# Performance work log

Hardware: AMD Instinct MI355X
Metric: run time of the kernel (lower is better)

## Reference

```python
import math, functools
import jax, jax.numpy as jnp
from jax import lax

D_MODEL = 1024
BATCH = 4
SEQ = 8192
DEPTH = 2

GRID_W = 64
CTX_LEN = 256
HEAD_DIM = 64
N_FREQ = HEAD_DIM // 4
ROPE_THETA = 10000.0
Q_BLOCK = 128
A_HEADS = 8
A_KV_HEADS = 2
LRU_WIDTH = 512
LRU_BLOCKS = 8
LRU_BW = LRU_WIDTH // LRU_BLOCKS
CONV_WIDTH = 4
LRU_C = 8.0
C_HEADS = 4
C_VDIM = 2 * HEAD_DIM
N_BRANCH = 3
BRANCH_W = 512
N_EXPERTS = 16
EC_FACTOR = 2
D_EXPERT = 2752
DN_ALPHA = (2 * DEPTH) ** 0.25
DN_BETA = (8 * DEPTH) ** -0.25
LN_EPS = 1e-5
RMS_EPS = 1e-6

A_Q = A_HEADS * HEAD_DIM
A_KV = A_KV_HEADS * HEAD_DIM
C_QK = C_HEADS * 2 * HEAD_DIM
C_V = C_HEADS * C_VDIM
SPLITS = (A_Q, A_KV, A_KV, LRU_WIDTH, LRU_WIDTH, C_QK, C_QK, C_V, N_BRANCH * D_MODEL)
SPLIT_IDX = tuple(sum(SPLITS[:i + 1]) for i in range(len(SPLITS) - 1))
D_IN = sum(SPLITS)


def layer_norm(x, g, b):
    xf = x.astype(jnp.float32)
    mu = jnp.mean(xf, -1, keepdims=True)
    var = jnp.mean(jnp.square(xf - mu), -1, keepdims=True)
    return ((xf - mu) * lax.rsqrt(var + LN_EPS)).astype(x.dtype) * g + b


def rms_norm(x, g):
    xf = x.astype(jnp.float32)
    return (xf * lax.rsqrt(jnp.mean(jnp.square(xf), -1, keepdims=True) + RMS_EPS)).astype(x.dtype) * g


def rope_tables(seq, dtype):
    rows = seq // GRID_W
    row = jnp.repeat(jnp.arange(rows, dtype=jnp.int32), GRID_W)
    col = jnp.tile(jnp.arange(GRID_W, dtype=jnp.int32), rows)
    inv = ROPE_THETA ** (-jnp.arange(N_FREQ, dtype=jnp.float32) / N_FREQ)
    ang = jnp.stack([row, col], -1).astype(jnp.float32)[..., None] * inv
    return jnp.cos(ang).astype(dtype), jnp.sin(ang).astype(dtype)


def apply_rope(x, cos, sin):
    b, s, h, _ = x.shape
    xr = x.reshape(b, s, h, 2, 2, N_FREQ)
    x1, x2 = xr[..., 0, :], xr[..., 1, :]
    cs, sn = cos[None, :, None], sin[None, :, None]
    out = jnp.stack([x1 * cs - x2 * sn, x2 * cs + x1 * sn], axis=-2)
    return out.reshape(x.shape)


def gqa_chunk(q, k, v):
    s = jnp.einsum("bqkgd,bnkd->bkgqn", q, k).astype(jnp.float32)
    p = jax.nn.softmax(s, axis=-1).astype(v.dtype)
    return jnp.einsum("bkgqn,bnkd->bqkgd", p, v)


def diff_chunk(q, k, v, lam):
    s = jnp.einsum("bqhjd,bnhjd->bhjqn", q, k).astype(jnp.float32)
    p = jax.nn.softmax(s, axis=-1)
    a = (p[:, :, 0] - lam * p[:, :, 1]).astype(v.dtype)
    return jnp.einsum("bhqn,bnhe->bqhe", a, v)


def blockwise(chunk_fn, q, *kv):
    b, s = q.shape[:2]
    qb = jnp.moveaxis(q.reshape((b, s // Q_BLOCK, Q_BLOCK) + q.shape[2:]), 1, 0)
    o = lax.map(lambda qi: chunk_fn(qi, *kv), qb)
    o = jnp.moveaxis(o, 0, 1)
    return o.reshape((b, s) + o.shape[3:])


def depthwise_conv(x, w, bias):
    left = CONV_WIDTH // 2
    y = lax.conv_general_dilated(
        x, w[:, None, :], window_strides=(1,), padding=[(left, CONV_WIDTH - 1 - left)],
        dimension_numbers=("NWC", "WIO", "NWC"), feature_group_count=x.shape[-1])
    return y + bias


def lru_gates(u, w_a, b_a, w_x, b_x, lam):
    ub = u.reshape(u.shape[:-1] + (LRU_BLOCKS, LRU_BW))
    r = jax.nn.sigmoid(jnp.einsum("btgi,gij->btgj", ub, w_a).reshape(u.shape) + b_a)
    i = jax.nn.sigmoid(jnp.einsum("btgi,gij->btgj", ub, w_x).reshape(u.shape) + b_x)
    log_a = -LRU_C * r.astype(jnp.float32) * jax.nn.softplus(-lam.astype(jnp.float32))
    a = jnp.exp(log_a)
    bterm = jnp.sqrt(-jnp.expm1(2.0 * log_a)) * (i * u).astype(jnp.float32)
    return a, bterm


def linear_scan(a, b, h0, reverse):
    if reverse:
        a, b = jnp.flip(a, 1), jnp.flip(b, 1)
    comb = lambda l, r: (l[0] * r[0], r[0] * l[1] + r[1])
    acum, hz = lax.associative_scan(comb, (a, b), axis=1)
    h = hz + acum * h0[:, None, :]
    return jnp.flip(h, 1) if reverse else h


def rglru(x, xc, conv_w, conv_b, w_a, b_a, w_x, b_x, lam, need_ctx):
    u = depthwise_conv(x, conv_w, conv_b)
    uc = depthwise_conv(xc, conv_w, conv_b)
    h0 = jnp.zeros((x.shape[0], x.shape[-1]), jnp.float32)
    hs_l, hs_c = [], []
    for d, rev in ((0, False), (1, True)):
        a_c, b_c = lru_gates(uc, w_a[d], b_a[d], w_x[d], b_x[d], lam[d])
        h_c = linear_scan(a_c, b_c, h0, rev)
        a_l, b_l = lru_gates(u, w_a[d], b_a[d], w_x[d], b_x[d], lam[d])
        hs_l.append(linear_scan(a_l, b_l, h_c[:, 0] if rev else h_c[:, -1], rev))
        hs_c.append(h_c)
    y = (hs_l[0] + hs_l[1]).astype(x.dtype)
    yc = (hs_c[0] + hs_c[1]).astype(x.dtype) if need_ctx else None
    return y, yc


def diff_post(y, g, lam_init):
    y = rms_norm(y, g) * (1.0 - lam_init)
    return y.reshape(y.shape[:2] + (-1,))


def merge_branches(ya, yb, yc, gm, w_branch, w_out):
    br = jnp.stack([ya, yb, yc], axis=-2)
    p = jnp.einsum("btni,nid->btnd", br, w_branch)
    gates = jax.nn.sigmoid(gm.reshape(gm.shape[:-1] + (N_BRANCH, D_MODEL)))
    return jnp.sum(gates * p, axis=-2) @ w_out


def token_mixer(h, hc, cos, sin, w_in, a_q_norm, a_k_norm, conv_w, conv_b, lw_a, lb_a, lw_x, lb_x,
                llam, diff_lambda, diff_subln, w_branch, w_out, lam_init, need_ctx):
    b, s, _ = h.shape
    lc = hc.shape[1]
    grp = A_HEADS // A_KV_HEADS
    scale = HEAD_DIM ** -0.5
    qa, ka, va, xb, gb, qc, kc, vc, gm = jnp.split(h @ w_in, SPLIT_IDX, axis=-1)
    qa_c, ka_c, va_c, xb_c, gb_c, qc_c, kc_c, vc_c, gm_c = jnp.split(hc @ w_in, SPLIT_IDX, axis=-1)

    qa = apply_rope(rms_norm(qa.reshape(b, s, A_HEADS, HEAD_DIM), a_q_norm), cos, sin) * scale
    ka = apply_rope(rms_norm(ka.reshape(b, s, A_KV_HEADS, HEAD_DIM), a_k_norm), cos, sin)
    ka_c = rms_norm(ka_c.reshape(b, lc, A_KV_HEADS, HEAD_DIM), a_k_norm)
    va_c = va_c.reshape(b, lc, A_KV_HEADS, HEAD_DIM)
    ka_all = jnp.concatenate([ka_c, ka], axis=1)
    va_all = jnp.concatenate([va_c, va.reshape(b, s, A_KV_HEADS, HEAD_DIM)], axis=1)
    ya = blockwise(gqa_chunk, qa.reshape(b, s, A_KV_HEADS, grp, HEAD_DIM), ka_all, va_all)
    ya = ya.reshape(b, s, A_Q)

    hb, hb_c = rglru(xb, xb_c, conv_w, conv_b, lw_a, lb_a, lw_x, lb_x, llam, need_ctx)
    yb = hb * jax.nn.gelu(gb)

    lq1, lk1, lq2, lk2 = diff_lambda.astype(jnp.float32)
    lam = jnp.exp(jnp.sum(lq1 * lk1)) - jnp.exp(jnp.sum(lq2 * lk2)) + lam_init
    qc = apply_rope(qc.reshape(b, s, 2 * C_HEADS, HEAD_DIM), cos, sin).reshape(b, s, C_HEADS, 2, HEAD_DIM) * scale
    kc = apply_rope(kc.reshape(b, s, 2 * C_HEADS, HEAD_DIM), cos, sin).reshape(b, s, C_HEADS, 2, HEAD_DIM)
    kc_c = kc_c.reshape(b, lc, C_HEADS, 2, HEAD_DIM)
    vc_c = vc_c.reshape(b, lc, C_HEADS, C_VDIM)
    kc_all = jnp.concatenate([kc_c, kc], axis=1)
    vc_all = jnp.concatenate([vc_c, vc.reshape(b, s, C_HEADS, C_VDIM)], axis=1)
    yc = diff_post(blockwise(functools.partial(diff_chunk, lam=lam), qc, kc_all, vc_all), diff_subln, lam_init)

    o = merge_branches(ya, yb, yc, gm, w_branch, w_out)
    if not need_ctx:
        return o, None

    qa_c = rms_norm(qa_c.reshape(b, lc, A_HEADS, HEAD_DIM), a_q_norm) * scale
    ya_c = gqa_chunk(qa_c.reshape(b, lc, A_KV_HEADS, grp, HEAD_DIM), ka_c, va_c).reshape(b, lc, A_Q)
    yb_c = hb_c * jax.nn.gelu(gb_c)
    qc_c = qc_c.reshape(b, lc, C_HEADS, 2, HEAD_DIM) * scale
    yc_c = diff_post(diff_chunk(qc_c, kc_c, vc_c, lam), diff_subln, lam_init)
    oc = merge_branches(ya_c, yb_c, yc_c, gm_c, w_branch, w_out)
    return o, oc


def expert_choice(h, w_router, w_gate, w_up, w_down):
    b, n, d = h.shape
    cap = EC_FACTOR * n // N_EXPERTS
    aff = jax.nn.softmax((h @ w_router).astype(jnp.float32), axis=-1)
    vals, idx = lax.top_k(jnp.swapaxes(aff, 1, 2), cap)
    flat_idx = idx.reshape(b, -1)
    xg = jax.vmap(lambda hb, ib: hb[ib])(h, flat_idx).reshape(b, N_EXPERTS, cap, d)
    act = jax.nn.silu(jnp.einsum("becd,edf->becf", xg, w_gate)) * jnp.einsum("becd,edf->becf", xg, w_up)
    out = jnp.einsum("becf,efd->becd", act, w_down) * vals[..., None].astype(h.dtype)
    return jax.vmap(lambda ob, ib: jnp.zeros((n, d), h.dtype).at[ib].add(ob))(out.reshape(b, -1, d), flat_idx)


def setup_inputs(seed: int = 0) -> dict:
    key = jax.random.key(seed)
    ks = jax.random.split(key, 32)
    L, D, E, F = DEPTH, D_MODEL, N_EXPERTS, D_EXPERT
    nrm = lambda k, shape, sd: jax.random.normal(k, shape, jnp.float32) * sd
    u = jax.random.uniform(ks[13], (L, 2, LRU_WIDTH), jnp.float32, 0.9, 0.999)
    a = u ** (1.0 / LRU_C)
    return {
        "x": nrm(ks[0], (BATCH, SEQ, D), 1.0),
        "c": nrm(ks[1], (BATCH, D), 1.0),
        "ctx": nrm(ks[2], (BATCH, CTX_LEN, D), 1.0),
        "c_ctx": nrm(ks[3], (D,), 1.0),
        "w_ada": nrm(ks[4], (L, D, 6 * D), 0.5 * D ** -0.5),
        "b_ada": nrm(ks[5], (L, 6 * D), 0.02),
        "w_in": nrm(ks[6], (L, D, D_IN), D ** -0.5),
        "a_q_norm": 1.0 + nrm(ks[7], (L, HEAD_DIM), 0.02),
        "a_k_norm": 1.0 + nrm(ks[8], (L, HEAD_DIM), 0.02),
        "lru_conv_w": nrm(ks[9], (L, CONV_WIDTH, LRU_WIDTH), CONV_WIDTH ** -0.5),
        "lru_conv_b": nrm(ks[10], (L, LRU_WIDTH), 0.02),
        "lru_w_a": nrm(ks[11], (L, 2, LRU_BLOCKS, LRU_BW, LRU_BW), LRU_BW ** -0.5),
        "lru_b_a": nrm(ks[12], (L, 2, LRU_WIDTH), 0.02),
        "lru_w_x": nrm(ks[14], (L, 2, LRU_BLOCKS, LRU_BW, LRU_BW), LRU_BW ** -0.5),
        "lru_b_x": nrm(ks[15], (L, 2, LRU_WIDTH), 0.02),
        "lru_lambda": jnp.log(a) - jnp.log1p(-a),
        "diff_lambda": nrm(ks[16], (L, 4, HEAD_DIM), 0.1),
        "diff_subln": 1.0 + nrm(ks[17], (L, C_VDIM), 0.02),
        "w_branch": nrm(ks[18], (L, N_BRANCH, BRANCH_W, D), BRANCH_W ** -0.5 * DN_BETA),
        "w_out": nrm(ks[19], (L, D, D), D ** -0.5 * DN_BETA),
        "ln1_g": 1.0 + nrm(ks[20], (L, D), 0.02),
        "ln1_b": nrm(ks[21], (L, D), 0.02),
        "w_router": nrm(ks[22], (L, D, E), D ** -0.5),
        "w_gate": nrm(ks[23], (L, E, D, F), D ** -0.5),
        "w_up": nrm(ks[24], (L, E, D, F), D ** -0.5),
        "w_down": nrm(ks[25], (L, E, F, D), F ** -0.5 * DN_BETA),
        "ln2_g": 1.0 + nrm(ks[26], (L, D), 0.02),
# ... rest of the reference not shown
```

## Files before the change

### kernel.hip

```cpp
#include <hip/hip_runtime.h>
#include <hip/hip_bf16.h>
#include <cstdio>
#include <cstdint>
#include <cmath>

#ifndef MK_PER_PHASE
#define MK_PER_PHASE 0
#endif

constexpr int D = 1024, NB = 4, SEQ = 8192, CTX = 256, DEPTH = 2;
constexpr int T = NB * SEQ;
constexpr int TC = NB * CTX;
constexpr int R = T + TC;
constexpr int KVL = CTX + SEQ;
constexpr int DIN = 6400;
constexpr int NE = 16, FF = 2752, FFP = 2816, CAP = 1024, CAPC = 32;
constexpr int EROWS = 4352;
constexpr int MROWS = NE * EROWS;
constexpr float LN_EPS = 1e-5f, RMS_EPS = 1e-6f;
constexpr float DN_ALPHA = 1.41421356237309515f;
constexpr float WSC_GU = 32.0f, WSC_D = 128.0f;
constexpr float C2 = 0.125f * 1.4426950408889634f;

constexpr size_t al256(size_t x) { return (x + 255) & ~(size_t)255; }
// ... 641 lines not shown
    VRD(3); SBAR(); GAPA(C0=__builtin_amdgcn_mfma_f32_32x32x16_bf16(kf[6],qr[3],C0,0,0,0),   P1[10],P1[11],P1[12],P1[13], pw3[0]=PKW(P1,8), pw3[1]=PKW(P1,10), pw3); \
    VRD(7); SBAR(); GAPA(C1=__builtin_amdgcn_mfma_f32_32x32x16_bf16(kf[7],qr[3],C1,0,0,0),   P1[14],P1[15],0.f,0.f,       pw3[2]=PKW(P1,12),pw3[3]=PKW(P1,14), pw3); \
    l_reg+=sacc; \
    if(GK){DMA_K((t)+3,sl_cur);} if(GV){DMA_V((t)+1,sl_next);} \
    CMASK(C0,C1,t); \
    if constexpr(!NOMAX){ float a=MX3(C0[0],C0[1],C1[0]),b=MX3(C0[2],C0[3],C1[1]); a=MX3(a,C1[2],C1[3]); \
      _Pragma("unroll") for(int r=4;r<16;r+=4){a=MX3(a,C0[r],C0[r+1]);b=MX3(b,C0[r+2],C0[r+3]);a=MX3(a,C1[r],C1[r+1]);b=MX3(b,C1[r+2],C1[r+3]);} \
      float rm=__builtin_fmaxf(a,b); { auto rr=__builtin_amdgcn_permlane32_swap(__float_as_uint(rm),__float_as_uint(rm),false,false); rm=__builtin_fmaxf(__uint_as_float(rr[0]),__uint_as_float(rr[1])); } \
      resc=false; \
      if(__builtin_expect(__any(rm>(float)THRL),0)){ const float dl=__builtin_fmaxf(rm,0.f); mhat+=dl; \
        _Pragma("unroll") for(int r=0;r<16;++r){C0[r]-=dl;C1[r]-=dl;} \
        _Pragma("unroll") for(int r=0;r<16;++r)negm[r]=-mhat; asm volatile("":"+v"(negm)); \
        const float f=__builtin_amdgcn_exp2f(-dl); l_reg*=f; if(hi==0)wsf[r32]=f; resc=true; } } \
    SBAR(); \
    GAPB(o[0]=__builtin_amdgcn_mfma_f32_32x32x16_bf16(PAF(0),VFR(0),o[0],0,0,0), C0,0); \
    GAPB(o[1]=__builtin_amdgcn_mfma_f32_32x32x16_bf16(PAF(0),VFR(4),o[1],0,0,0), C0,4); \
    KRD(GL,0); GAPB(o[0]=__builtin_amdgcn_mfma_f32_32x32x16_bf16(PAF(1),VFR(1),o[0],0,0,0), C0,8); \
    KRD(GL,1); GAPB(o[1]=__builtin_amdgcn_mfma_f32_32x32x16_bf16(PAF(1),VFR(5),o[1],0,0,0), C0,12); \
    KRD(GL,2); GAPB(o[0]=__builtin_amdgcn_mfma_f32_32x32x16_bf16(PAF(2),VFR(2),o[0],0,0,0), C1,0); \
    KRD(GL,3); GAPB(o[1]=__builtin_amdgcn_mfma_f32_32x32x16_bf16(PAF(2),VFR(6),o[1],0,0,0), C1,4); \
    GAPB(o[0]=__builtin_amdgcn_mfma_f32_32x32x16_bf16(PAF(3),VFR(3),o[0],0,0,0), C1,8); \
    GAPB(o[1]=__builtin_amdgcn_mfma_f32_32x32x16_bf16(PAF(3),VFR(7),o[1],0,0,0), C1,12); \
    }while(0)
  int t=1;
  #undef CMASK
  #define CMASK(P0,P1,t) do{}while(0)
  for(;t+5<NT;t+=2){
    STEP(pB0,pB1,pA0,pA1,t,true,true,true);     WAIT_BAR(2); RESC(); ROT();
    STEP(pA0,pA1,pB0,pB1,t+1,true,true,true);   WAIT_BAR(2); RESC(); ROT();
  }
  #undef CMASK
  #define CMASK(P0,P1,t) do{}while(0)
  #define ENDW(tt) do{ if((tt)+3<NT){WAIT_BAR(2);} else if((tt)+2<NT){WAIT_BAR(1);} else {WAIT_BAR(0);} }while(0)
  for(;t+1<NT;t+=2){
    STEP(pB0,pB1,pA0,pA1,t,(t+3<NT),(t+1<NT),(t+1<NT));       ENDW(t);   RESC(); ROT();
    STEP(pA0,pA1,pB0,pB1,t+1,(t+4<NT),(t+2<NT),(t+2<NT));     ENDW(t+1); RESC(); ROT();
  }
  STEP(pB0,pB1,pA0,pA1,NT-1,false,false,false); RESC();
  { float sacc=pB0[0]+pB0[1]; _Pragma("unroll") for(int r=2;r<16;++r)sacc+=pB0[r]; _Pragma("unroll") for(int r=0;r<16;++r)sacc+=pB1[r]; l_reg+=sacc;
    pw0=(u32x4){PKW(pB0,0),PKW(pB0,2),PKW(pB0,4),PKW(pB0,6)};pw1=(u32x4){PKW(pB0,8),PKW(pB0,10),PKW(pB0,12),PKW(pB0,14)};pw2=(u32x4){PKW(pB1,0),PKW(pB1,2),PKW(pB1,4),PKW(pB1,6)};pw3=(u32x4){PKW(pB1,8),PKW(pB1,10),PKW(pB1,12),PKW(pB1,14)};
    SBAR(); pv(o,vb0+sl_cur,PAF(0),PAF(1),PAF(2),PAF(3)); }
  #undef PKW
  #undef PAF
  #undef VFR
  #undef PIN
  #undef MX3
  #undef GAPA
  #undef GAPB
  #undef EX
  #undef VRD
  #undef KRD
  #undef STEP
  #undef ENDW
  {auto rr=__builtin_amdgcn_permlane32_swap(__float_as_uint(l_reg),__float_as_uint(l_reg),false,false);l_reg=__uint_as_float(rr[0])+__uint_as_float(rr[1]);}
  if(hi==0)wsf[32+r32]=l_reg;asm volatile("s_waitcnt lgkmcnt(0)":::"memory");
  float rli[16];
  #pragma unroll
  for(int r=0;r<16;++r)rli[r]=__builtin_amdgcn_rcpf(wsf[32+crow(r,hi)]);
  bf16*Ow=Ou+(long)(wid*QBLK)*op;
  { bf16*stg=(bf16*)(shm+LDS_OST)+wid*2048;
    #pragma unroll
    for(int r=0;r<16;++r){const int orow=crow(r,hi);
      #pragma unroll
      for(int d0=0;d0<2;++d0)stg[orow*64+d0*32+r32]=__float2bfloat16(o[d0][r]*rli[r]);}
    asm volatile("s_waitcnt lgkmcnt(0)":::"memory");
    #pragma unroll
    for(int i=0;i<4;++i){const int row=i*8+(lane>>3),ch=lane&7; const u32x4 v=*(const u32x4*)(stg+row*64+ch*8); ATTN_STORE16(Ow+(long)row*op+ch*8,v);} }
  asm volatile("s_waitcnt lgkmcnt(0)\n\ts_barrier":::"memory");
  #undef DMA_K
  #undef DMA_V
  #undef CMASK
  #undef START
  #undef RESC
  #undef ROT
}

constexpr int U2_K=0, U2_V=4*SLOTB, U2_WS=8*SLOTB, U2_OST=U2_WS+NW*64*4;
__device__ __forceinline__ void attn_unit2(const bf16*Qu,int qp,const bf16*__restrict__ Kh,int kp,const bf16*__restrict__ Vh,int vp,bf16*Ou,int op,int NT,char*shm,int tid_in){
  int tid_=tid_in; asm volatile("":"+v"(tid_));
  const int tid=tid_,lane=tid&63,r32=lane&31,hi=lane>>5; const int wid=__builtin_amdgcn_readfirstlane(tid>>6);
  const bf16*Qw=Qu+(long)(wid*64)*qp;
  const unsigned lds0=(unsigned)(uintptr_t)shm;
  float*wsf=(float*)(shm+U2_WS)+wid*64;
  const bf16*ksrc=Kh+(long)lane*kp+wid*8;
  const bf16*vsrc=Vh+(long)(16*(wid&3)+(lane>>2))*vp+(wid>>2)*32+(lane&3)*8;
  const unsigned kdst=lds0+U2_K+wid*1024, vdst=lds0+U2_V+wid*1024;
  #define DMA_K(t,slot) glds16(ksrc+(long)(t)*KVBLK*kp,(unsigned)__builtin_amdgcn_readfirstlane(kdst+(slot)))
  #define DMA_V(t,slot) glds16(vsrc+(long)(t)*KVBLK*vp,(unsigned)__builtin_amdgcn_readfirstlane(vdst+(slot)))
  const lds_cptr shm3=(lds_cptr)shm; const lds_cptr kp0=shm3+U2_K+hi*1024+r32*16; const lds_cptr vp0=shm3+U2_V+((lane>>4)&1)*32+(lane&3)*8+(4*hi+((lane&15)>>2))*64;
  DMA_K(0,0);DMA_V(0,0);DMA_K(1,SLOTB);DMA_V(1,SLOTB);DMA_K(2,2*SLOTB);DMA_V(2,2*SLOTB);
  bf16x8 qa[4],qb[4];
  #pragma unroll
  for(int d0=0;d0<4;++d0){qa[d0]=*reinterpret_cast<const bf16x8*>(&Qw[(long)r32*qp+d0*16+hi*8]);qb[d0]=*reinterpret_cast<const bf16x8*>(&Qw[(long)(32+r32)*qp+d0*16+hi*8]);}
  float la=0.f,lb=0.f; f32x16 oa[2],ob[2]; oa[0]=f32x16{};oa[1]=f32x16{};ob[0]=f32x16{};ob[1]=f32x16{};
  asm volatile("s_waitcnt vmcnt(0) lgkmcnt(0)\n\ts_barrier":::"memory");
  int sl_cur=0,sl_n1=SLOTB,sl_n3=3*SLOTB;
  bf16x8 kf[8]; kload8(kf,kp0);
  f32x16 a0,a1,b0,b1; const f32x16 z16=f32x16{}; u32x4 pa[4],pb[4];
  #define MF(k,q,c) __builtin_amdgcn_mfma_f32_32x32x16_bf16(k,q,c,0,0,0)
  #define X4(P,B) do{ P[B]=__builtin_amdgcn_exp2f(P[B]); P[B+1]=__builtin_amdgcn_exp2f(P[B+1]); P[B+2]=__builtin_amdgcn_exp2f(P[B+2]); P[B+3]=__builtin_amdgcn_exp2f(P[B+3]); asm volatile("":"+v"(P)); SBAR(); }while(0)
  #define SP4(SUM,P,B,PW,H) do{ SUM+=P[B]; SUM+=P[B+1]; SUM+=P[B+2]; SUM+=P[B+3]; asm volatile("":"+v"(SUM)); PW[(H)*2]=cvtpk_s(P[B],P[B+1]); PW[(H)*2+1]=cvtpk_s(P[B+2],P[B+3]); asm volatile("":"+v"(PW)); SBAR(); }while(0)
  #pragma unroll
  for(int d0=0;d0<4;++d0){ a0=MF(kf[2*d0],qa[d0],d0==0?z16:a0); a1=MF(kf[2*d0+1],qa[d0],d0==0?z16:a1); }
  #pragma unroll
  for(int r=0;r<16;++r){a0[r]=__builtin_amdgcn_exp2f(a0[r]);a1[r]=__builtin_amdgcn_exp2f(a1[r]);}
  for(int t=0;t<NT;++t){
    if(t>0){ if(t+2<NT) asm volatile("s_waitcnt vmcnt(2) lgkmcnt(0)\n\ts_barrier":::"memory"); else asm volatile("s_waitcnt vmcnt(0) lgkmcnt(0)\n\ts_barrier":::"memory"); }
    if(t+3<NT){DMA_K(t+3,sl_n3);DMA_V(t+3,sl_n3);}
    const bool nx=t+1<NT; const lds_cptr vq=vp0+sl_cur; s16x4 vlo[8],vhi[8]; float sa=0.f,sb=0.f;
    #define VLD() do{ _Pragma("unroll") for(int i=0;i<8;++i){ vlo[i]=vtr(vq+((i>>2)*4096+(i&3)*1024)); vhi[i]=vtr(vq+((i>>2)*4096+(i&3)*1024+512)); } }while(0)
    #define VF(i) (bf16x8){vlo[i][0],vlo[i][1],vlo[i][2],vlo[i][3],vhi[i][0],vhi[i][1],vhi[i][2],vhi[i][3]}
    b0=MF(kf[0],qb[0],z16); SP4(sa,a0,0,pa[0],0);  b1=MF(kf[1],qb[0],z16); SP4(sa,a0,4,pa[0],1);
    b0=MF(kf[2],qb[1],b0);  SP4(sa,a0,8,pa[1],0);  b1=MF(kf[3],qb[1],b1);  SP4(sa,a0,12,pa[1],1);
    b0=MF(kf[4],qb[2],b0);  SP4(sa,a1,0,pa[2],0);  b1=MF(kf[5],qb[2],b1);  SP4(sa,a1,4,pa[2],1);
    b0=MF(kf[6],qb[3],b0);  SP4(sa,a1,8,pa[3],0);  b1=MF(kf[7],qb[3],b1);  SP4(sa,a1,12,pa[3],1);
    la+=sa;
    VLD(); if(nx) kload8(kf,kp0+sl_n1);
    #define PVA(ks,d0) oa[d0]=MF(__builtin_bit_cast(bf16x8,pa[ks]),VF((ks)+4*(d0)),oa[d0])
    #define PVB(ks,d0) ob[d0]=MF(__builtin_bit_cast(bf16x8,pb[ks]),VF((ks)+4*(d0)),ob[d0])
    PVA(0,0); X4(b0,0); PVA(0,1); X4(b0,4); PVA(1,0); X4(b0,8); PVA(1,1); X4(b0,12);
    PVA(2,0); X4(b1,0); PVA(2,1); X4(b1,4); PVA(3,0); X4(b1,8); PVA(3,1); X4(b1,12);
    if(nx){ a0=MF(kf[0],qa[0],z16); } SP4(sb,b0,0,pb[0],0);  if(nx){ a1=MF(kf[1],qa[0],z16); } SP4(sb,b0,4,pb[0],1);
    if(nx){ a0=MF(kf[2],qa[1],a0); }  SP4(sb,b0,8,pb[1],0);  if(nx){ a1=MF(kf[3],qa[1],a1); }  SP4(sb,b0,12,pb[1],1);
    if(nx){ a0=MF(kf[4],qa[2],a0); }  SP4(sb,b1,0,pb[2],0);  if(nx){ a1=MF(kf[5],qa[2],a1); }  SP4(sb,b1,4,pb[2],1);
    if(nx){ a0=MF(kf[6],qa[3],a0); }  SP4(sb,b1,8,pb[3],0);  if(nx){ a1=MF(kf[7],qa[3],a1); }  SP4(sb,b1,12,pb[3],1);
    lb+=sb;
    VLD(); SBAR();
    PVB(0,0); if(nx) X4(a0,0); PVB(0,1); if(nx) X4(a0,4); PVB(1,0); if(nx) X4(a0,8); PVB(1,1); if(nx) X4(a0,12);
    PVB(2,0); if(nx) X4(a1,0); PVB(2,1); if(nx) X4(a1,4); PVB(3,0); if(nx) X4(a1,8); PVB(3,1); if(nx) X4(a1,12);
    SBAR();
    #undef VLD
    #undef VF
    #undef PVA
    #undef PVB
    sl_cur=(sl_cur==3*SLOTB)?0:sl_cur+SLOTB; sl_n1=(sl_n1==3*SLOTB)?0:sl_n1+SLOTB; sl_n3=(sl_n3==3*SLOTB)?0:sl_n3+SLOTB;
  }
  #undef MF
  #undef X4
  #undef SP4
  bf16*stg=(bf16*)(shm+U2_OST)+wid*2048;
  #pragma unroll
  for(int blk=0;blk<2;++blk){ float l_reg=blk?lb:la; const f32x16 o0=blk?ob[0]:oa[0], o1=blk?ob[1]:oa[1];
    {auto rr=__builtin_amdgcn_permlane32_swap(__float_as_uint(l_reg),__float_as_uint(l_reg),false,false);l_reg=__uint_as_float(rr[0])+__uint_as_float(rr[1]);}
    if(hi==0)wsf[32+r32]=l_reg;asm volatile("s_waitcnt lgkmcnt(0)":::"memory");
    float rli[16];
    #pragma unroll
    for(int r=0;r<16;++r)rli[r]=__builtin_amdgcn_rcpf(wsf[32+crow(r,hi)]);
    #pragma unroll
    for(int r=0;r<16;++r){const int orow=crow(r,hi); stg[orow*64+r32]=__float2bfloat16(o0[r]*rli[r]); stg[orow*64+32+r32]=__float2bfloat16(o1[r]*rli[r]);}
    asm volatile("s_waitcnt lgkmcnt(0)":::"memory");
    bf16*Ow=Ou+(long)(wid*64+blk*32)*op;
    #pragma unroll
    for(int i=0;i<4;++i){const int row=i*8+(lane>>3),ch=lane&7; const u32x4 v=*(const u32x4*)(stg+row*64+ch*8); ATTN_STORE16(Ow+(long)row*op+ch*8,v);}
    asm volatile("s_waitcnt lgkmcnt(0)":::"memory"); }
  asm volatile("s_waitcnt lgkmcnt(0)\n\ts_barrier":::"memory");
  #undef DMA_K
  #undef DMA_V
}
constexpr int V2_LDS_K=0, V2_LDS_V=3*8192, V2_LDS_WS=V2_LDS_V+3*16384, V2_LDS_OST=V2_LDS_WS+NW*64*4, V2_LDS_BYTES=V2_LDS_OST+NW*4096;
__device__ __forceinline__ void qkt0(f32x16&p0,f32x16&p1,const char*Kslot,const bf16x8*qr,int r32,int hi){
  const char*kb=Kslot+hi*1024+r32*16; const f32x16 z=f32x16{};
  #pragma unroll
  for(int d0=0;d0<4;++d0){
    const bf16x8 b0=*reinterpret_cast<const bf16x8*>(kb+d0*2048);
    const bf16x8 b1=*reinterpret_cast<const bf16x8*>(kb+d0*2048+512);
    if(d0==0){p0=__builtin_amdgcn_mfma_f32_32x32x16_bf16(b0,qr[0],z,0,0,0);p1=__builtin_amdgcn_mfma_f32_32x32x16_bf16(b1,qr[0],z,0,0,0);}
    else{p0=__builtin_amdgcn_mfma_f32_32x32x16_bf16(b0,qr[d0],p0,0,0,0);p1=__builtin_amdgcn_mfma_f32_32x32x16_bf16(b1,qr[d0],p1,0,0,0);}}
}
__device__ __forceinline__ void pv4(f32x16*o,int vb,bf16x8 pa0,bf16x8 pa1,bf16x8 pa2,bf16x8 pa3){
  #pragma unroll
  for(int d0=0;d0<4;++d0){s16x4 lo[4],hi[4];
    #pragma unroll
    for(int ks=0;ks<4;++ks){
      asm volatile("ds_read_b64_tr_b16 %0,%1 offset:%c2":"=&v"(lo[ks]):"v"(vb),"i"(d0*4096+ks*1024):"memory");
      asm volatile("ds_read_b64_tr_b16 %0,%1 offset:%c2":"=&v"(hi[ks]):"v"(vb),"i"(d0*4096+ks*1024+512):"memory");}
    asm volatile("s_waitcnt lgkmcnt(0)":::"memory");SBAR();
    #define PK(k) (bf16x8){lo[k][0],lo[k][1],lo[k][2],lo[k][3],hi[k][0],hi[k][1],hi[k][2],hi[k][3]}
    o[d0]=__builtin_amdgcn_mfma_f32_32x32x16_bf16(pa0,PK(0),o[d0],0,0,0);
    o[d0]=__builtin_amdgcn_mfma_f32_32x32x16_bf16(pa1,PK(1),o[d0],0,0,0);
    o[d0]=__builtin_amdgcn_mfma_f32_32x32x16_bf16(pa2,PK(2),o[d0],0,0,0);
// ... 70 lines not shown
      _Pragma("unroll") for(int r=4;r<16;r+=4){a=MX3(a,C0[r],C0[r+1]);b=MX3(b,C0[r+2],C0[r+3]);a=MX3(a,C1[r],C1[r+1]);b=MX3(b,C1[r+2],C1[r+3]);} \
      float rm=__builtin_fmaxf(a,b); { auto rr=__builtin_amdgcn_permlane32_swap(__float_as_uint(rm),__float_as_uint(rm),false,false); rm=__builtin_fmaxf(__uint_as_float(rr[0]),__uint_as_float(rr[1])); } \
      resc=false; const float rel=rm-mhat; \
      if(__builtin_expect(__any(rel>(float)THRL),0)){ const float dl=__builtin_fmaxf(rel,0.f); mhat+=dl; \
        const float f=__builtin_amdgcn_exp2f(-dl); l_reg*=f; if(hi==0)wsf[r32]=f; resc=true; } } \
    SBAR(); \
    GAPB(PVM(0),C0,0);  VNEXT(0); \
    GAPB(PVM(1),C0,2);  VNEXT(1); \
    GAPB(PVM(2),C0,4);  VNEXT(2); \
    GAPB(PVM(3),C0,6);  VNEXT(3); \
    KRD(GL,0); GAPB(PVM(4),C0,8);  VNEXT(4); \
    GAPB(PVM(5),C0,10); VNEXT(5); \
    GAPB(PVM(6),C0,12); VNEXT(6); \
    KRD(GL,1); GAPB(PVM(7),C0,14); VNEXT(7); \
    GAPB(PVM(8),C1,0);  VNEXT(8); \
    GAPB(PVM(9),C1,2);  VNEXT(9); \
    KRD(GL,2); GAPB(PVM(10),C1,4); VNEXT(10); \
    GAPB(PVM(11),C1,6); \
    GAPB(PVM(12),C1,8); \
    KRD(GL,3); GAPB(PVM(13),C1,10); \
    GAPB(PVM(14),C1,12); \
    GAPB(PVM(15),C1,14); \
    }while(0)
  int t=1;
  for(;t+5<NT;t+=2){
    STEP(pB0,pB1,pA0,pA1,t,true,true,true);     WAIT_BAR(3); RESC(); ROT();
    STEP(pA0,pA1,pB0,pB1,t+1,true,true,true);   WAIT_BAR(3); RESC(); ROT();
  }
  #define ENDW(tt) do{ if((tt)+3<NT){WAIT_BAR(3);} else if((tt)+2<NT){WAIT_BAR(2);} else {WAIT_BAR(0);} }while(0)
  for(;t+1<NT;t+=2){
    STEP(pB0,pB1,pA0,pA1,t,(t+3<NT),(t+1<NT),(t+1<NT));       ENDW(t);   RESC(); ROT();
    STEP(pA0,pA1,pB0,pB1,t+1,(t+4<NT),(t+2<NT),(t+2<NT));     ENDW(t+1); RESC(); ROT();
  }
  STEP(pB0,pB1,pA0,pA1,NT-1,false,false,false); RESC();
  { float sacc=pB0[0]+pB0[1]; _Pragma("unroll") for(int r=2;r<16;++r)sacc+=pB0[r]; _Pragma("unroll") for(int r=0;r<16;++r)sacc+=pB1[r]; l_reg+=sacc;
    pw0=(u32x4){PKW(pB0,0),PKW(pB0,2),PKW(pB0,4),PKW(pB0,6)};pw1=(u32x4){PKW(pB0,8),PKW(pB0,10),PKW(pB0,12),PKW(pB0,14)};pw2=(u32x4){PKW(pB1,0),PKW(pB1,2),PKW(pB1,4),PKW(pB1,6)};pw3=(u32x4){PKW(pB1,8),PKW(pB1,10),PKW(pB1,12),PKW(pB1,14)};
    SBAR(); pv4(o,vb0+2*sl_cur,PAF(0),PAF(1),PAF(2),PAF(3)); }
  #undef PKW
  #undef PAF
  #undef VWF
  #undef PIN
  #undef MX3
  #undef GAPA
  #undef GAPB
  #undef EXS
  #undef VRD
  #undef KRD
  #undef PVM
  #undef PAF_SEL
  #undef VNEXT
  #undef STEP
  #undef ENDW
  {auto rr=__builtin_amdgcn_permlane32_swap(__float_as_uint(l_reg),__float_as_uint(l_reg),false,false);l_reg=__uint_as_float(rr[0])+__uint_as_float(rr[1]);}
  if(hi==0)wsf[32+r32]=l_reg;asm volatile("s_waitcnt lgkmcnt(0)":::"memory");
  float rli[16];
  #pragma unroll
  for(int r=0;r<16;++r)rli[r]=__builtin_amdgcn_rcpf(wsf[32+crow(r,hi)]);
// ... 756 lines not shown
                s[q] += (v[q][j][0] + v[q][j][1]) + (v[q][j][2] + v[q][j][3]); }
#pragma unroll
        for (int q = 0; q < 2; ++q) mean[q] = wave_sum(s[q]) * (1.0f / D);
#pragma unroll
        for (int q = 0; q < 2; ++q) { float qq = 0.f;
#pragma unroll
            for (int j = 0; j < 4; ++j) { v[q][j] = v[q][j] - mean[q]; qq += (v[q][j][0] * v[q][j][0] + v[q][j][1] * v[q][j][1]) + (v[q][j][2] * v[q][j][2] + v[q][j][3] * v[q][j][3]); }
            s[q] = qq; }
#pragma unroll
        for (int q = 0; q < 2; ++q) rstd[q] = 1.0f / sqrtf(wave_sum(s[q]) * (1.0f / D) + LN_EPS);
        const float* md1 = (const float*)(X.ws + WS_MOD) + (size_t)(1 * 5 + (isc ? 4 : b)) * 6144;
#pragma unroll
        for (int j = 0; j < 4; ++j) { const int c = 4 * X.lane + 256 * j; const f32x4 g4 = *(const f32x4*)(lg + c), b4 = *(const f32x4*)(lb + c);
#pragma unroll
            for (int q = 0; q < 2; ++q) { const f32x4 y = v[q][j] * rstd[q] * g4 + b4;
                if (l == 0) { *(f32x4*)(X2 + (size_t)(r0 + q) * D + c) = y;
                    const f32x4 h = y * (*(const f32x4*)(md1 + 1024 + c) + 1.0f) + *(const f32x4*)(md1 + c);
                    v2u wv; wv.x = cvt_pk_bf16(h[0], h[1]); wv.y = cvt_pk_bf16(h[2], h[3]); *(v2u*)(XH + (size_t)(r0 + q) * D + c) = wv;
                    *(unsigned*)(X.ws + WS_XH8 + (size_t)(r0 + q) * D + c) = pg8::pk_fp8x4(h[0], h[1], h[2], h[3]); }
                else *(f32x4*)((float*)(GAS float*)a->out + (size_t)(r0 + q) * D + c) = y; } }
    }
#undef LN2_FETCH
}
__device__ __forceinline__ int lane_now() { int l_; asm volatile("v_mbcnt_lo_u32_b32 %0, -1, 0\n\tv_mbcnt_hi_u32_b32 %0, -1, %0" : "=v"(l_)); return l_; }
__device__ __forceinline__ void ph_attention(const Ctx& X, CArgs a, int l, unsigned char* lds_generic, bool need_ctx) {
    using attn_body::attn_unit; using attn_body::attn_unit_v128; typedef attn_body::bf16 abf;
    const abf* QA = (const abf*)(X.ws + WS_QA); const abf* KA = (const abf*)(X.ws + WS_KA); const abf* VA = (const abf*)(X.ws + WS_VA);
    const abf* QC = (const abf*)(X.ws + WS_QC); const abf* KC = (const abf*)(X.ws + WS_KC); const abf* VC = (const abf*)(X.ws + WS_VC);
    abf* YA = (abf*)(X.ws + WS_BR); abf* DO = (abf*)(X.ws + WS_DO);
    int cvk = CV_IN_LRU; const int gwc = X.vcu * NWAVES + X.wave, ngwc = X.G * NWAVES;
    bool nomax; { float gq = fabsf(inp(a, I_AQN)[l * 64 + lane_now()]), gk = fabsf(inp(a, I_AKN)[l * 64 + lane_now()]);
#pragma unroll
        for (int o = 1; o < 64; o <<= 1) { gq = fmaxf(gq, __shfl_xor(gq, o)); gk = fmaxf(gk, __shfl_xor(gk, o)); }
        const float bound = 64.0f * C2 * gq * gk * 1.02f;
        nomax = __builtin_amdgcn_readfirstlane((int)(bound < 40.0f)) != 0; }
    bool nomaxd; { const unsigned* nw = (const unsigned*)(X.ws + WS_CTL) + CW_NRM + 2 * l;
        const float mq = __uint_as_float(__hip_atomic_load(nw, __ATOMIC_RELAXED, __HIP_MEMORY_SCOPE_AGENT)), mk = __uint_as_float(__hip_atomic_load(nw + 1, __ATOMIC_RELAXED, __HIP_MEMORY_SCOPE_AGENT));
        const float boundd = C2 * sqrtf(mq * mk) * 1.02f;
        nomaxd = __builtin_amdgcn_readfirstlane((int)(boundd < 60.0f && mq > 0.0f && mk > 0.0f)) != 0; }
#define ATT_CV() do { if (cvk < CV_IN_ATT) { const bool two_ = cvk + 1 < CV_IN_ATT; \
        CvItem c0_ = cv_make(a, X.ws, l, gwc + cvk * ngwc, lane_now()); f32x4 v_[16]; unsigned pk_[4][4]; cv_load(v_, c0_); cv_pack8(v_, c0_.scale, pk_); \
        asm volatile("" ::: "memory"); __builtin_amdgcn_sched_barrier(0); \
        CvItem c1_ = c0_; if (two_) { c1_ = cv_make(a, X.ws, l, gwc + (cvk + 1) * ngwc, lane_now()); cv_load(v_, c1_); } \
        __builtin_amdgcn_sched_barrier(0); cv_store8(pk_, c0_, lane_now()); \
        if (two_) { cv_pack8(v_, c1_.scale, pk_); cv_store8(pk_, c1_, lane_now()); } cvk += 2; } } while (0)
    const int ng = nomax ? 512 : 1024, nun2 = ng + 1024 + (need_ctx ? 64 : 0);
    for (int U = X.vcu; U < nun2; U += X.G) {
        if (U < ng) {
            if (nomax) { const int qb = U & 15, h = (U >> 4) & 7, b = U >> 7; const size_t qrow = (size_t)b * SEQ + qb * 512;
                attn_body::attn_unit2(QA + qrow * 512 + h * 64, 512, KA + (size_t)b * KVL * 128 + (h >> 2) * 64, 128, VA + (size_t)b * KVL * 128 + (h >> 2) * 64, 128, YA + qrow * 512 + h * 64, 512, KVL / 64, (char*)lds_generic + RING_OFF, (X.wave << 6) | lane_now());
                ATT_CV(); }
            else { const int qb = U & 31, h = (U >> 5) & 7, b = U >> 8; const size_t qrow = (size_t)b * SEQ + qb * 256;
                attn_unit<8, false>(QA + qrow * 512 + h * 64, 512, KA + (size_t)b * KVL * 128 + (h >> 2) * 64, 128, VA + (size_t)b * KVL * 128 + (h >> 2) * 64, 128, YA + qrow * 512 + h * 64, 512, KVL / 64, (char*)lds_generic + RING_OFF, (X.wave << 6) | lane_now()); }
        } else if (U >= ng + 1024 && U < ng + 1024 + 32) { const int V = U - ng - 1024, h = V & 7, b = V >> 3; const size_t qrow = (size_t)T + b * CTX;
            if (nomax) attn_unit<8, true>(QA + qrow * 512 + h * 64, 512, KA + (size_t)b * KVL * 128 + (h >> 2) * 64, 128, VA + (size_t)b * KVL * 128 + (h >> 2) * 64, 128, YA + qrow * 512 + h * 64, 512, CTX / 64, (char*)lds_generic + RING_OFF, (X.wave << 6) | lane_now());
            else attn_unit<8, false>(QA + qrow * 512 + h * 64, 512, KA + (size_t)b * KVL * 128 + (h >> 2) * 64, 128, VA + (size_t)b * KVL * 128 + (h >> 2) * 64, 128, YA + qrow * 512 + h * 64, 512, CTX / 64, (char*)lds_generic + RING_OFF, (X.wave << 6) | lane_now());
        } else { int b, hj, NT; size_t qrow;
            if (U < ng + 1024) { const int V = U - ng, qb = V & 31; hj = (V >> 5) & 7; b = V >> 8; qrow = (size_t)b * SEQ + qb * 256; NT = KVL / 64; }
            else { const int V = U - ng - 1024 - 32; hj = V & 7; b = V >> 3; qrow = (size_t)T + b * CTX; NT = CTX / 64; }
            const int hc = hj >> 1, j = hj & 1;
            if (nomaxd) attn_unit_v128<8, true>(QC + qrow * 512 + hj * 64, 512, KC + (size_t)b * KVL * 512 + hj * 64, 512, VC + (size_t)b * KVL * 512 + hc * 128, 512, DO + (size_t)j * R * 512 + qrow * 512 + hc * 128, 512, NT, (char*)lds_generic + RING_OFF, (X.wave << 6) | lane_now());
            else attn_unit_v128<8, false>(QC + qrow * 512 + hj * 64, 512, KC + (size_t)b * KVL * 512 + hj * 64, 512, VC + (size_t)b * KVL * 512 + hc * 128, 512, DO + (size_t)j * R * 512 + qrow * 512 + hc * 128, 512, NT, (char*)lds_generic + RING_OFF, (X.wave << 6) | lane_now());
        }
        ATT_CV();
    }
    while (cvk < CV_IN_ATT) ATT_CV();
#undef ATT_CV
}

__device__ __forceinline__ bool grid_bar_fn(const XcdBarrier& bar, int tid) { XcdBarrier b2_ = bar; asm volatile("" : "+s"(b2_.x)); xcd_barrier(b2_, tid); return true; }
constexpr int PH_PER_LAYER = 12, N_PHASES = 2 + DEPTH * PH_PER_LAYER;
__global__ void __launch_bounds__(NWAVES * 64, 2) fwd_kernel(Args args) {
    extern __shared__ __attribute__((aligned(16))) unsigned char lds[];
    Ctx X;
    const int wave0 = __builtin_amdgcn_readfirstlane((int)threadIdx.x >> 6);
#define MK_TID() ({ int l_; asm volatile("v_mbcnt_lo_u32_b32 %0, -1, 0\n\tv_mbcnt_hi_u32_b32 %0, -1, %0" : "=v"(l_)); (wave0 << 6) | l_; })
    X.lds = (LAS unsigned char*)lds; X.tid = MK_TID(); X.lane = X.tid & 63; X.wave = wave0;
    X.G = gridDim.x; { const int bx = blockIdx.x; X.vcu = (X.G % 8 == 0) ? (bx % 8) * (X.G / 8) + bx / 8 : bx; }
    X.ws = args.ws;
    gu32* ctl = (gu32*)(args.ws + WS_CTL);
    volatile LAS unsigned* MISC = (volatile LAS unsigned*)(X.lds + MISC_OFF);
    for (int u = X.tid; u < (LDS_BYTES - LDSCTL_OFF) / 4; u += NWAVES * 64) ((LAS unsigned*)(X.lds + LDSCTL_OFF))[u] = 0u;
    __syncthreads();
#if MK_PER_PHASE
#define GRID_BAR() do { } while (0)
// ... 114 lines not shown
```

Measured before the change: 6.369 ms.

## Drop attn_unit2 path, unify attention scheduling, raise wave priority in no-max loops

Removes the 512-row two-block attention unit (attn_unit2) used when the no-max path applied, and routes all GQA units through attn_unit with 256-row blocks, giving a fixed 2048(+64) unit schedule. It adds s_setprio(1) for waves 4-7 during the main loop of the no-max attention kernels, so those waves get issue priority and the waves in a workgroup drift apart, staggering MFMA and exp work. It also replaces repeated lane_now() asm calls with the cached X.lane and X.tid. The risk is that the no-max path does more units with less K/V reuse per unit, and that the priority skew could unbalance waves at barriers.

```diff
diff --git a/kernel.hip b/kernel.hip
--- a/kernel.hip
+++ b/kernel.hip
@@ -687,6 +687,7 @@
     GAPB(o[0]=__builtin_amdgcn_mfma_f32_32x32x16_bf16(PAF(3),VFR(3),o[0],0,0,0), C1,8); \
     GAPB(o[1]=__builtin_amdgcn_mfma_f32_32x32x16_bf16(PAF(3),VFR(7),o[1],0,0,0), C1,12); \
     }while(0)
+  if(NOMAX&&wid>=4)__builtin_amdgcn_s_setprio(1);
   int t=1;
   #undef CMASK
   #define CMASK(P0,P1,t) do{}while(0)
@@ -702,6 +703,7 @@
     STEP(pA0,pA1,pB0,pB1,t+1,(t+4<NT),(t+2<NT),(t+2<NT));     ENDW(t+1); RESC(); ROT();
   }
   STEP(pB0,pB1,pA0,pA1,NT-1,false,false,false); RESC();
+  if(NOMAX)__builtin_amdgcn_s_setprio(0);
   { float sacc=pB0[0]+pB0[1]; _Pragma("unroll") for(int r=2;r<16;++r)sacc+=pB0[r]; _Pragma("unroll") for(int r=0;r<16;++r)sacc+=pB1[r]; l_reg+=sacc;
     pw0=(u32x4){PKW(pB0,0),PKW(pB0,2),PKW(pB0,4),PKW(pB0,6)};pw1=(u32x4){PKW(pB0,8),PKW(pB0,10),PKW(pB0,12),PKW(pB0,14)};pw2=(u32x4){PKW(pB1,0),PKW(pB1,2),PKW(pB1,4),PKW(pB1,6)};pw3=(u32x4){PKW(pB1,8),PKW(pB1,10),PKW(pB1,12),PKW(pB1,14)};
     SBAR(); pv(o,vb0+sl_cur,PAF(0),PAF(1),PAF(2),PAF(3)); }
@@ -738,89 +740,6 @@
   #undef START
   #undef RESC
   #undef ROT
-}
-
-constexpr int U2_K=0, U2_V=4*SLOTB, U2_WS=8*SLOTB, U2_OST=U2_WS+NW*64*4;
-__device__ __forceinline__ void attn_unit2(const bf16*Qu,int qp,const bf16*__restrict__ Kh,int kp,const bf16*__restrict__ Vh,int vp,bf16*Ou,int op,int NT,char*shm,int tid_in){
-  int tid_=tid_in; asm volatile("":"+v"(tid_));
-  const int tid=tid_,lane=tid&63,r32=lane&31,hi=lane>>5; const int wid=__builtin_amdgcn_readfirstlane(tid>>6);
-  const bf16*Qw=Qu+(long)(wid*64)*qp;
-  const unsigned lds0=(unsigned)(uintptr_t)shm;
-  float*wsf=(float*)(shm+U2_WS)+wid*64;
-  const bf16*ksrc=Kh+(long)lane*kp+wid*8;
-  const bf16*vsrc=Vh+(long)(16*(wid&3)+(lane>>2))*vp+(wid>>2)*32+(lane&3)*8;
-  const unsigned kdst=lds0+U2_K+wid*1024, vdst=lds0+U2_V+wid*1024;
-  #define DMA_K(t,slot) glds16(ksrc+(long)(t)*KVBLK*kp,(unsigned)__builtin_amdgcn_readfirstlane(kdst+(slot)))
-  #define DMA_V(t,slot) glds16(vsrc+(long)(t)*KVBLK*vp,(unsigned)__builtin_amdgcn_readfirstlane(vdst+(slot)))
-  const lds_cptr shm3=(lds_cptr)shm; const lds_cptr kp0=shm3+U2_K+hi*1024+r32*16; const lds_cptr vp0=shm3+U2_V+((lane>>4)&1)*32+(lane&3)*8+(4*hi+((lane&15)>>2))*64;
-  DMA_K(0,0);DMA_V(0,0);DMA_K(1,SLOTB);DMA_V(1,SLOTB);DMA_K(2,2*SLOTB);DMA_V(2,2*SLOTB);
-  bf16x8 qa[4],qb[4];
-  #pragma unroll
-  for(int d0=0;d0<4;++d0){qa[d0]=*reinterpret_cast<const bf16x8*>(&Qw[(long)r32*qp+d0*16+hi*8]);qb[d0]=*reinterpret_cast<const bf16x8*>(&Qw[(long)(32+r32)*qp+d0*16+hi*8]);}
-  float la=0.f,lb=0.f; f32x16 oa[2],ob[2]; oa[0]=f32x16{};oa[1]=f32x16{};ob[0]=f32x16{};ob[1]=f32x16{};
-  asm volatile("s_waitcnt vmcnt(0) lgkmcnt(0)\n\ts_barrier":::"memory");
-  int sl_cur=0,sl_n1=SLOTB,sl_n3=3*SLOTB;
-  bf16x8 kf[8]; kload8(kf,kp0);
-  f32x16 a0,a1,b0,b1; const f32x16 z16=f32x16{}; u32x4 pa[4],pb[4];
-  #define MF(k,q,c) __builtin_amdgcn_mfma_f32_32x32x16_bf16(k,q,c,0,0,0)
-  #define X4(P,B) do{ P[B]=__builtin_amdgcn_exp2f(P[B]); P[B+1]=__builtin_amdgcn_exp2f(P[B+1]); P[B+2]=__builtin_amdgcn_exp2f(P[B+2]); P[B+3]=__builtin_amdgcn_exp2f(P[B+3]); asm volatile("":"+v"(P)); SBAR(); }while(0)
-  #define SP4(SUM,P,B,PW,H) do{ SUM+=P[B]; SUM+=P[B+1]; SUM+=P[B+2]; SUM+=P[B+3]; asm volatile("":"+v"(SUM)); PW[(H)*2]=cvtpk_s(P[B],P[B+1]); PW[(H)*2+1]=cvtpk_s(P[B+2],P[B+3]); asm volatile("":"+v"(PW)); SBAR(); }while(0)
-  #pragma unroll
-  for(int d0=0;d0<4;++d0){ a0=MF(kf[2*d0],qa[d0],d0==0?z16:a0); a1=MF(kf[2*d0+1],qa[d0],d0==0?z16:a1); }
-  #pragma unroll
-  for(int r=0;r<16;++r){a0[r]=__builtin_amdgcn_exp2f(a0[r]);a1[r]=__builtin_amdgcn_exp2f(a1[r]);}
-  for(int t=0;t<NT;++t){
-    if(t>0){ if(t+2<NT) asm volatile("s_waitcnt vmcnt(2) lgkmcnt(0)\n\ts_barrier":::"memory"); else asm volatile("s_waitcnt vmcnt(0) lgkmcnt(0)\n\ts_barrier":::"memory"); }
-    if(t+3<NT){DMA_K(t+3,sl_n3);DMA_V(t+3,sl_n3);}
-    const bool nx=t+1<NT; const lds_cptr vq=vp0+sl_cur; s16x4 vlo[8],vhi[8]; float sa=0.f,sb=0.f;
-    #define VLD() do{ _Pragma("unroll") for(int i=0;i<8;++i){ vlo[i]=vtr(vq+((i>>2)*4096+(i&3)*1024)); vhi[i]=vtr(vq+((i>>2)*4096+(i&3)*1024+512)); } }while(0)
-    #define VF(i) (bf16x8){vlo[i][0],vlo[i][1],vlo[i][2],vlo[i][3],vhi[i][0],vhi[i][1],vhi[i][2],vhi[i][3]}
-    b0=MF(kf[0],qb[0],z16); SP4(sa,a0,0,pa[0],0);  b1=MF(kf[1],qb[0],z16); SP4(sa,a0,4,pa[0],1);
-    b0=MF(kf[2],qb[1],b0);  SP4(sa,a0,8,pa[1],0);  b1=MF(kf[3],qb[1],b1);  SP4(sa,a0,12,pa[1],1);
-    b0=MF(kf[4],qb[2],b0);  SP4(sa,a1,0,pa[2],0);  b1=MF(kf[5],qb[2],b1);  SP4(sa,a1,4,pa[2],1);
-    b0=MF(kf[6],qb[3],b0);  SP4(sa,a1,8,pa[3],0);  b1=MF(kf[7],qb[3],b1);  SP4(sa,a1,12,pa[3],1);
-    la+=sa;
-    VLD(); if(nx) kload8(kf,kp0+sl_n1);
-    #define PVA(ks,d0) oa[d0]=MF(__builtin_bit_cast(bf16x8,pa[ks]),VF((ks)+4*(d0)),oa[d0])
-    #define PVB(ks,d0) ob[d0]=MF(__builtin_bit_cast(bf16x8,pb[ks]),VF((ks)+4*(d0)),ob[d0])
-    PVA(0,0); X4(b0,0); PVA(0,1); X4(b0,4); PVA(1,0); X4(b0,8); PVA(1,1); X4(b0,12);
-    PVA(2,0); X4(b1,0); PVA(2,1); X4(b1,4); PVA(3,0); X4(b1,8); PVA(3,1); X4(b1,12);
-    if(nx){ a0=MF(kf[0],qa[0],z16); } SP4(sb,b0,0,pb[0],0);  if(nx){ a1=MF(kf[1],qa[0],z16); } SP4(sb,b0,4,pb[0],1);
-    if(nx){ a0=MF(kf[2],qa[1],a0); }  SP4(sb,b0,8,pb[1],0);  if(nx){ a1=MF(kf[3],qa[1],a1); }  SP4(sb,b0,12,pb[1],1);
-    if(nx){ a0=MF(kf[4],qa[2],a0); }  SP4(sb,b1,0,pb[2],0);  if(nx){ a1=MF(kf[5],qa[2],a1); }  SP4(sb,b1,4,pb[2],1);
-    if(nx){ a0=MF(kf[6],qa[3],a0); }  SP4(sb,b1,8,pb[3],0);  if(nx){ a1=MF(kf[7],qa[3],a1); }  SP4(sb,b1,12,pb[3],1);
-    lb+=sb;
-    VLD(); SBAR();
-    PVB(0,0); if(nx) X4(a0,0); PVB(0,1); if(nx) X4(a0,4); PVB(1,0); if(nx) X4(a0,8); PVB(1,1); if(nx) X4(a0,12);
-    PVB(2,0); if(nx) X4(a1,0); PVB(2,1); if(nx) X4(a1,4); PVB(3,0); if(nx) X4(a1,8); PVB(3,1); if(nx) X4(a1,12);
-    SBAR();
-    #undef VLD
-    #undef VF
-    #undef PVA
-    #undef PVB
-    sl_cur=(sl_cur==3*SLOTB)?0:sl_cur+SLOTB; sl_n1=(sl_n1==3*SLOTB)?0:sl_n1+SLOTB; sl_n3=(sl_n3==3*SLOTB)?0:sl_n3+SLOTB;
-  }
-  #undef MF
-  #undef X4
-  #undef SP4
-  bf16*stg=(bf16*)(shm+U2_OST)+wid*2048;
-  #pragma unroll
-  for(int blk=0;blk<2;++blk){ float l_reg=blk?lb:la; const f32x16 o0=blk?ob[0]:oa[0], o1=blk?ob[1]:oa[1];
-    {auto rr=__builtin_amdgcn_permlane32_swap(__float_as_uint(l_reg),__float_as_uint(l_reg),false,false);l_reg=__uint_as_float(rr[0])+__uint_as_float(rr[1]);}
-    if(hi==0)wsf[32+r32]=l_reg;asm volatile("s_waitcnt lgkmcnt(0)":::"memory");
-    float rli[16];
-    #pragma unroll
-    for(int r=0;r<16;++r)rli[r]=__builtin_amdgcn_rcpf(wsf[32+crow(r,hi)]);
-    #pragma unroll
-    for(int r=0;r<16;++r){const int orow=crow(r,hi); stg[orow*64+r32]=__float2bfloat16(o0[r]*rli[r]); stg[orow*64+32+r32]=__float2bfloat16(o1[r]*rli[r]);}
-    asm volatile("s_waitcnt lgkmcnt(0)":::"memory");
-    bf16*Ow=Ou+(long)(wid*64+blk*32)*op;
-    #pragma unroll
-    for(int i=0;i<4;++i){const int row=i*8+(lane>>3),ch=lane&7; const u32x4 v=*(const u32x4*)(stg+row*64+ch*8); ATTN_STORE16(Ow+(long)row*op+ch*8,v);}
-    asm volatile("s_waitcnt lgkmcnt(0)":::"memory"); }
-  asm volatile("s_waitcnt lgkmcnt(0)\n\ts_barrier":::"memory");
-  #undef DMA_K
-  #undef DMA_V
 }
 constexpr int V2_LDS_K=0, V2_LDS_V=3*8192, V2_LDS_WS=V2_LDS_V+3*16384, V2_LDS_OST=V2_LDS_WS+NW*64*4, V2_LDS_BYTES=V2_LDS_OST+NW*4096;
 __device__ __forceinline__ void qkt0(f32x16&p0,f32x16&p1,const char*Kslot,const bf16x8*qr,int r32,int hi){
@@ -937,6 +856,7 @@
     GAPB(PVM(14),C1,12); \
     GAPB(PVM(15),C1,14); \
     }while(0)
+  if(NOMAX&&wid>=4)__builtin_amdgcn_s_setprio(1);
   int t=1;
   for(;t+5<NT;t+=2){
     STEP(pB0,pB1,pA0,pA1,t,true,true,true);     WAIT_BAR(3); RESC(); ROT();
@@ -948,6 +868,7 @@
     STEP(pA0,pA1,pB0,pB1,t+1,(t+4<NT),(t+2<NT),(t+2<NT));     ENDW(t+1); RESC(); ROT();
   }
   STEP(pB0,pB1,pA0,pA1,NT-1,false,false,false); RESC();
+  if(NOMAX)__builtin_amdgcn_s_setprio(0);
   { float sacc=pB0[0]+pB0[1]; _Pragma("unroll") for(int r=2;r<16;++r)sacc+=pB0[r]; _Pragma("unroll") for(int r=0;r<16;++r)sacc+=pB1[r]; l_reg+=sacc;
     pw0=(u32x4){PKW(pB0,0),PKW(pB0,2),PKW(pB0,4),PKW(pB0,6)};pw1=(u32x4){PKW(pB0,8),PKW(pB0,10),PKW(pB0,12),PKW(pB0,14)};pw2=(u32x4){PKW(pB1,0),PKW(pB1,2),PKW(pB1,4),PKW(pB1,6)};pw3=(u32x4){PKW(pB1,8),PKW(pB1,10),PKW(pB1,12),PKW(pB1,14)};
     SBAR(); pv4(o,vb0+2*sl_cur,PAF(0),PAF(1),PAF(2),PAF(3)); }
@@ -1750,14 +1671,14 @@
     }
 #undef LN2_FETCH
 }
-__device__ __forceinline__ int lane_now() { int l_; asm volatile("v_mbcnt_lo_u32_b32 %0, -1, 0\n\tv_mbcnt_hi_u32_b32 %0, -1, %0" : "=v"(l_)); return l_; }
 __device__ __forceinline__ void ph_attention(const Ctx& X, CArgs a, int l, unsigned char* lds_generic, bool need_ctx) {
     using attn_body::attn_unit; using attn_body::attn_unit_v128; typedef attn_body::bf16 abf;
     const abf* QA = (const abf*)(X.ws + WS_QA); const abf* KA = (const abf*)(X.ws + WS_KA); const abf* VA = (const abf*)(X.ws + WS_VA);
     const abf* QC = (const abf*)(X.ws + WS_QC); const abf* KC = (const abf*)(X.ws + WS_KC); const abf* VC = (const abf*)(X.ws + WS_VC);
     abf* YA = (abf*)(X.ws + WS_BR); abf* DO = (abf*)(X.ws + WS_DO);
+    const int nunits = 2048 + (need_ctx ? 64 : 0);
     int cvk = CV_IN_LRU; const int gwc = X.vcu * NWAVES + X.wave, ngwc = X.G * NWAVES;
-    bool nomax; { float gq = fabsf(inp(a, I_AQN)[l * 64 + lane_now()]), gk = fabsf(inp(a, I_AKN)[l * 64 + lane_now()]);
+    bool nomax; { float gq = fabsf(inp(a, I_AQN)[l * 64 + X.lane]), gk = fabsf(inp(a, I_AKN)[l * 64 + X.lane]);
 #pragma unroll
         for (int o = 1; o < 64; o <<= 1) { gq = fmaxf(gq, __shfl_xor(gq, o)); gk = fmaxf(gk, __shfl_xor(gk, o)); }
         const float bound = 64.0f * C2 * gq * gk * 1.02f;
@@ -1767,28 +1688,24 @@
         const float boundd = C2 * sqrtf(mq * mk) * 1.02f;
         nomaxd = __builtin_amdgcn_readfirstlane((int)(boundd < 60.0f && mq > 0.0f && mk > 0.0f)) != 0; }
 #define ATT_CV() do { if (cvk < CV_IN_ATT) { const bool two_ = cvk + 1 < CV_IN_ATT; \
-        CvItem c0_ = cv_make(a, X.ws, l, gwc + cvk * ngwc, lane_now()); f32x4 v_[16]; unsigned pk_[4][4]; cv_load(v_, c0_); cv_pack8(v_, c0_.scale, pk_); \
+        CvItem c0_ = cv_make(a, X.ws, l, gwc + cvk * ngwc, X.lane); f32x4 v_[16]; unsigned pk_[4][4]; cv_load(v_, c0_); cv_pack8(v_, c0_.scale, pk_); \
         asm volatile("" ::: "memory"); __builtin_amdgcn_sched_barrier(0); \
-        CvItem c1_ = c0_; if (two_) { c1_ = cv_make(a, X.ws, l, gwc + (cvk + 1) * ngwc, lane_now()); cv_load(v_, c1_); } \
-        __builtin_amdgcn_sched_barrier(0); cv_store8(pk_, c0_, lane_now()); \
-        if (two_) { cv_pack8(v_, c1_.scale, pk_); cv_store8(pk_, c1_, lane_now()); } cvk += 2; } } while (0)
-    const int ng = nomax ? 512 : 1024, nun2 = ng + 1024 + (need_ctx ? 64 : 0);
-    for (int U = X.vcu; U < nun2; U += X.G) {
-        if (U < ng) {
-            if (nomax) { const int qb = U & 15, h = (U >> 4) & 7, b = U >> 7; const size_t qrow = (size_t)b * SEQ + qb * 512;
-                attn_body::attn_unit2(QA + qrow * 512 + h * 64, 512, KA + (size_t)b * KVL * 128 + (h >> 2) * 64, 128, VA + (size_t)b * KVL * 128 + (h >> 2) * 64, 128, YA + qrow * 512 + h * 64, 512, KVL / 64, (char*)lds_generic + RING_OFF, (X.wave << 6) | lane_now());
-                ATT_CV(); }
-            else { const int qb = U & 31, h = (U >> 5) & 7, b = U >> 8; const size_t qrow = (size_t)b * SEQ + qb * 256;
-                attn_unit<8, false>(QA + qrow * 512 + h * 64, 512, KA + (size_t)b * KVL * 128 + (h >> 2) * 64, 128, VA + (size_t)b * KVL * 128 + (h >> 2) * 64, 128, YA + qrow * 512 + h * 64, 512, KVL / 64, (char*)lds_generic + RING_OFF, (X.wave << 6) | lane_now()); }
-        } else if (U >= ng + 1024 && U < ng + 1024 + 32) { const int V = U - ng - 1024, h = V & 7, b = V >> 3; const size_t qrow = (size_t)T + b * CTX;
-            if (nomax) attn_unit<8, true>(QA + qrow * 512 + h * 64, 512, KA + (size_t)b * KVL * 128 + (h >> 2) * 64, 128, VA + (size_t)b * KVL * 128 + (h >> 2) * 64, 128, YA + qrow * 512 + h * 64, 512, CTX / 64, (char*)lds_generic + RING_OFF, (X.wave << 6) | lane_now());
-            else attn_unit<8, false>(QA + qrow * 512 + h * 64, 512, KA + (size_t)b * KVL * 128 + (h >> 2) * 64, 128, VA + (size_t)b * KVL * 128 + (h >> 2) * 64, 128, YA + qrow * 512 + h * 64, 512, CTX / 64, (char*)lds_generic + RING_OFF, (X.wave << 6) | lane_now());
+        CvItem c1_ = c0_; if (two_) { c1_ = cv_make(a, X.ws, l, gwc + (cvk + 1) * ngwc, X.lane); cv_load(v_, c1_); } \
+        __builtin_amdgcn_sched_barrier(0); cv_store8(pk_, c0_, X.lane); \
+        if (two_) { cv_pack8(v_, c1_.scale, pk_); cv_store8(pk_, c1_, X.lane); } cvk += 2; } } while (0)
+    for (int U = X.vcu; U < nunits; U += X.G) {
+        const bool isd = (U >= 1024 && U < 2048) || U >= 2048 + 32;
+        if (!isd) { int b, h, NT; size_t qrow;
+            if (U < 1024) { const int qb = U & 31; h = (U >> 5) & 7; b = U >> 8; qrow = (size_t)b * SEQ + qb * 256; NT = KVL / 64; }
+            else { const int V = U - 2048; h = V & 7; b = V >> 3; qrow = (size_t)T + b * CTX; NT = CTX / 64; }
+            if (nomax) attn_unit<8, true>(QA + qrow * 512 + h * 64, 512, KA + (size_t)b * KVL * 128 + (h >> 2) * 64, 128, VA + (size_t)b * KVL * 128 + (h >> 2) * 64, 128, YA + qrow * 512 + h * 64, 512, NT, (char*)lds_generic + RING_OFF, X.tid);
+            else attn_unit<8, false>(QA + qrow * 512 + h * 64, 512, KA + (size_t)b * KVL * 128 + (h >> 2) * 64, 128, VA + (size_t)b * KVL * 128 + (h >> 2) * 64, 128, YA + qrow * 512 + h * 64, 512, NT, (char*)lds_generic + RING_OFF, X.tid);
         } else { int b, hj, NT; size_t qrow;
-            if (U < ng + 1024) { const int V = U - ng, qb = V & 31; hj = (V >> 5) & 7; b = V >> 8; qrow = (size_t)b * SEQ + qb * 256; NT = KVL / 64; }
-            else { const int V = U - ng - 1024 - 32; hj = V & 7; b = V >> 3; qrow = (size_t)T + b * CTX; NT = CTX / 64; }
+            if (U < 2048) { const int V = U - 1024, qb = V & 31; hj = (V >> 5) & 7; b = V >> 8; qrow = (size_t)b * SEQ + qb * 256; NT = KVL / 64; }
+            else { const int V = U - 2080; hj = V & 7; b = V >> 3; qrow = (size_t)T + b * CTX; NT = CTX / 64; }
             const int hc = hj >> 1, j = hj & 1;
-            if (nomaxd) attn_unit_v128<8, true>(QC + qrow * 512 + hj * 64, 512, KC + (size_t)b * KVL * 512 + hj * 64, 512, VC + (size_t)b * KVL * 512 + hc * 128, 512, DO + (size_t)j * R * 512 + qrow * 512 + hc * 128, 512, NT, (char*)lds_generic + RING_OFF, (X.wave << 6) | lane_now());
-            else attn_unit_v128<8, false>(QC + qrow * 512 + hj * 64, 512, KC + (size_t)b * KVL * 512 + hj * 64, 512, VC + (size_t)b * KVL * 512 + hc * 128, 512, DO + (size_t)j * R * 512 + qrow * 512 + hc * 128, 512, NT, (char*)lds_generic + RING_OFF, (X.wave << 6) | lane_now());
+            if (nomaxd) attn_unit_v128<8, true>(QC + qrow * 512 + hj * 64, 512, KC + (size_t)b * KVL * 512 + hj * 64, 512, VC + (size_t)b * KVL * 512 + hc * 128, 512, DO + (size_t)j * R * 512 + qrow * 512 + hc * 128, 512, NT, (char*)lds_generic + RING_OFF, X.tid);
+            else attn_unit_v128<8, false>(QC + qrow * 512 + hj * 64, 512, KC + (size_t)b * KVL * 512 + hj * 64, 512, VC + (size_t)b * KVL * 512 + hc * 128, 512, DO + (size_t)j * R * 512 + qrow * 512 + hc * 128, 512, NT, (char*)lds_generic + RING_OFF, X.tid);
         }
         ATT_CV();
     }
```

After: 6.266 ms. Within noise of the previous version (-1.6%).
